# Kernel optimization log

Measured on AMD Instinct MI355X. Metric: run time of the kernel, lower is better.

## Reference

```python
"""Hybrid bidirectional encoder trunk (DEPTH layers) applied to two request groups with shared weights.

Per layer: half-step SwiGLU -> parallel gated token mixers (FNet-style 2-D DFT channel groups | bidirectional
multi-scale retention, chunkwise form) merged by per-channel sigmoid gates and one output projection ->
cross-attention (4 heads) into 256 memory tokens -> half-step SwiGLU. Final RMSNorm.

Inputs:  x_prompt (BATCH, SEQ, D_MODEL), x_sample (DEC_BATCH, DEC_SEQ, D_MODEL),
         mem_prompt (BATCH, 256, D_MODEL), mem_sample (DEC_BATCH, 256, D_MODEL), weights stacked over DEPTH.
Outputs: (y_prompt (BATCH, SEQ, D_MODEL), y_sample (DEC_BATCH, DEC_SEQ, D_MODEL)).
"""
import jax, jax.numpy as jnp
from jax import lax

D_MODEL = 1024
BATCH = 8
SEQ = 2048
DEPTH = 4
DEC_BATCH = 1
DEC_SEQ = 16384

N_MEM = 256
D_FF = 2816
FOURIER_GROUPS = 4
FOURIER_GROUP_DIM = 128
FOURIER_WIDTH = FOURIER_GROUPS * FOURIER_GROUP_DIM
RET_HEADS = 4
RET_DK = 128
RET_DV = 256
RET_QK_WIDTH = RET_HEADS * RET_DK
RET_V_WIDTH = RET_HEADS * RET_DV
RET_CHUNK = 128
N_BRANCHES = 2
IN_WIDTH = FOURIER_WIDTH + 2 * RET_QK_WIDTH + 2 * RET_V_WIDTH + N_BRANCHES * D_MODEL
IN_SPLITS = (FOURIER_WIDTH,
             FOURIER_WIDTH + RET_QK_WIDTH,
             FOURIER_WIDTH + 2 * RET_QK_WIDTH,
             FOURIER_WIDTH + 2 * RET_QK_WIDTH + RET_V_WIDTH,
             FOURIER_WIDTH + 2 * RET_QK_WIDTH + 2 * RET_V_WIDTH)
XA_HEADS = 4
XA_HEAD_DIM = D_MODEL // XA_HEADS
ROPE_BASE = 10000.0
EPS = 1e-6


def rmsnorm(x, g):
    xf = x.astype(jnp.float32)
    y = xf * lax.rsqrt(jnp.mean(xf * xf, axis=-1, keepdims=True) + EPS)
    return (y * g.astype(jnp.float32)).astype(x.dtype)


def swiglu(h, w_in, w_out):
    gate, up = jnp.split(h @ w_in, 2, axis=-1)
    return (jax.nn.silu(gate) * up) @ w_out


def rotary(x, pos):
    d = x.shape[-1]
    half = d // 2
    inv = 1.0 / (ROPE_BASE ** (jnp.arange(half, dtype=jnp.float32) * 2.0 / d))
    ang = pos[:, None] * inv[None, :]
    cos = jnp.cos(ang)[None, :, None, :]
    sin = jnp.sin(ang)[None, :, None, :]
    x1, x2 = x[..., :half], x[..., half:]
    return jnp.concatenate([x1 * cos - x2 * sin, x2 * cos + x1 * sin], axis=-1)


def fourier_mix(hf):
    B, S, _ = hf.shape
    a = hf.astype(jnp.float32).reshape(B, S, FOURIER_GROUPS, FOURIER_GROUP_DIM)
    y = jnp.fft.fft2(a, axes=(1, 3), norm="ortho").real
    return y.reshape(B, S, FOURIER_WIDTH).astype(hf.dtype)


def retention_dir(q, k, v, log_gamma, strict):
    B, S, H, DK = q.shape
    DV = v.shape[-1]
    C = RET_CHUNK
    N = S // C
    qc = q.reshape(B, N, C, H, DK)
    kc = k.reshape(B, N, C, H, DK)
    vc = v.reshape(B, N, C, H, DV)
    idx = jnp.arange(C, dtype=jnp.float32)
    diff = idx[:, None] - idx[None, :]
    mask = (diff > 0) if strict else (diff >= 0)
    decay = jnp.where(mask[None], jnp.exp(log_gamma[:, None, None] * jnp.where(mask, diff, 0.0)[None]), 0.0)
    scores = jnp.einsum('bnchd,bnmhd->bnhcm', qc, kc) * decay[None, None]
    intra = jnp.einsum('bnhcm,bnmhe->bnche', scores, vc)
    xi = jnp.exp(log_gamma[None, :] * (idx[:, None] + 1.0))
    zeta = jnp.exp(log_gamma[None, :] * (C - 1.0 - idx[:, None]))
    g_chunk = jnp.exp(log_gamma * C)[None, :, None, None]
    upd = jnp.einsum('bnmhd,bnmhe->nbhde', kc * zeta[None, None, :, :, None], vc)

    def step(state, u):
        return g_chunk * state + u, state

    _, r_prev = lax.scan(step, jnp.zeros((B, H, DK, DV), jnp.float32), upd)
    cross = jnp.einsum('bnchd,nbhde->bnche', qc * xi[None, None, :, :, None], r_prev)
    return (intra + cross).reshape(B, S, H, DV)


def retention(hq, hk, hv, hg, decay_fwd, decay_bwd):
    B, S, _ = hq.shape
    pos = jnp.arange(S, dtype=jnp.float32)
    q = rotary(hq.astype(jnp.float32).reshape(B, S, RET_HEADS, RET_DK), pos)
    k = rotary(hk.astype(jnp.float32).reshape(B, S, RET_HEADS, RET_DK), pos) * (RET_DK ** -0.5)
    v = hv.astype(jnp.float32).reshape(B, S, RET_HEADS, RET_DV)
    lg_f = jax.nn.log_sigmoid(decay_fwd.astype(jnp.float32))
    lg_b = jax.nn.log_sigmoid(decay_bwd.astype(jnp.float32))
    y_f = retention_dir(q, k, v, lg_f, False)
    y_b = jnp.flip(retention_dir(jnp.flip(q, 1), jnp.flip(k, 1), jnp.flip(v, 1), lg_b, True), 1)
    y = y_f + y_b
    y = y * lax.rsqrt(jnp.mean(y * y, axis=-1, keepdims=True) + EPS)
    y = y.reshape(B, S, RET_V_WIDTH).astype(hg.dtype)
    return jax.nn.silu(hg) * y


def cross_attention(h, mem_n, wq, wkv, wo):
    B, S, _ = h.shape
    M = mem_n.shape[1]
    q = (h @ wq).reshape(B, S, XA_HEADS, XA_HEAD_DIM)
    k, v = jnp.split(mem_n @ wkv, 2, axis=-1)
    k = k.reshape(B, M, XA_HEADS, XA_HEAD_DIM)
    v = v.reshape(B, M, XA_HEADS, XA_HEAD_DIM)
    s = jnp.einsum('bshd,bmhd->bhsm', q, k).astype(jnp.float32) * (XA_HEAD_DIM ** -0.5)
    p = jax.nn.softmax(s, axis=-1).astype(v.dtype)
    o = jnp.einsum('bhsm,bmhd->bshd', p, v).reshape(B, S, D_MODEL)
    return o @ wo


def trunk(x, mem, ffn1_norm, ffn1_w_in, ffn1_w_out, mix_norm, mix_w_in, fourier_w, ret_decay_fwd,
          ret_decay_bwd, ret_w_out, mix_w_out, xa_norm, mem_norm, xa_wq, xa_wkv, xa_wo,
          ffn2_norm, ffn2_w_in, ffn2_w_out, final_norm):
    for l in range(DEPTH):
        x = x + 0.5 * swiglu(rmsnorm(x, ffn1_norm[l]), ffn1_w_in[l], ffn1_w_out[l])
        h = rmsnorm(x, mix_norm[l])
        hf, hq, hk, hv, hg, gates = jnp.split(h @ mix_w_in[l], IN_SPLITS, axis=-1)
        y_a = fourier_mix(hf) @ fourier_w[l]
        y_b = retention(hq, hk, hv, hg, ret_decay_fwd[l], ret_decay_bwd[l]) @ ret_w_out[l]
        g_a, g_b = jnp.split(jax.nn.sigmoid(gates), 2, axis=-1)
        x = x + (g_a * y_a + g_b * y_b) @ mix_w_out[l]
        x = x + cross_attention(rmsnorm(x, xa_norm[l]), rmsnorm(mem, mem_norm[l]), xa_wq[l], xa_wkv[l], xa_wo[l])
        x = x + 0.5 * swiglu(rmsnorm(x, ffn2_norm[l]), ffn2_w_in[l], ffn2_w_out[l])
    return rmsnorm(x, final_norm)


def setup_inputs(seed: int = 0) -> dict:
    key = jax.random.key(seed)
    ks = jax.random.split(key, 32)
    f32 = jnp.float32

    def w(k, shape, fan_in):
        return jax.random.normal(k, shape, f32) * (fan_in ** -0.5)

    def gain(k, shape):
        return 1.0 + 0.01 * jax.random.normal(k, shape, f32)

    base_logit = jnp.log(2.0 ** (5.0 + jnp.arange(RET_HEADS, dtype=f32)) - 1.0)
    return {
        "x_prompt": jax.random.normal(ks[0], (BATCH, SEQ, D_MODEL), f32),
        "x_sample": jax.random.normal(ks[1], (DEC_BATCH, DEC_SEQ, D_MODEL), f32),
        "mem_prompt": jax.random.normal(ks[2], (BATCH, N_MEM, D_MODEL), f32),
        "mem_sample": jax.random.normal(ks[3], (DEC_BATCH, N_MEM, D_MODEL), f32),
        "ffn1_norm": gain(ks[4], (DEPTH, D_MODEL)),
        "ffn1_w_in": w(ks[5], (DEPTH, D_MODEL, 2 * D_FF), D_MODEL),
        "ffn1_w_out": w(ks[6], (DEPTH, D_FF, D_MODEL), D_FF),
        "mix_norm": gain(ks[7], (DEPTH, D_MODEL)),
        "mix_w_in": w(ks[8], (DEPTH, D_MODEL, IN_WIDTH), D_MODEL),
        "fourier_w": w(ks[9], (DEPTH, FOURIER_WIDTH, D_MODEL), FOURIER_WIDTH),
        "ret_decay_fwd": base_logit[None, :] + 0.05 * jax.random.normal(ks[10], (DEPTH, RET_HEADS), f32),
        "ret_decay_bwd": base_logit[None, :] + 0.05 * jax.random.normal(ks[11], (DEPTH, RET_HEADS), f32),
        "ret_w_out": w(ks[12], (DEPTH, RET_V_WIDTH, D_MODEL), RET_V_WIDTH),
        "mix_w_out": w(ks[13], (DEPTH, D_MODEL, D_MODEL), D_MODEL),
        "xa_norm": gain(ks[14], (DEPTH, D_MODEL)),
        "mem_norm": gain(ks[15], (DEPTH, D_MODEL)),
        "xa_wq": w(ks[16], (DEPTH, D_MODEL, D_MODEL), D_MODEL),
        "xa_wkv": w(ks[17], (DEPTH, D_MODEL, 2 * D_MODEL), D_MODEL),
        "xa_wo": w(ks[18], (DEPTH, D_MODEL, D_MODEL), D_MODEL),
        "ffn2_norm": gain(ks[19], (DEPTH, D_MODEL)),
        "ffn2_w_in": w(ks[20], (DEPTH, D_MODEL, 2 * D_FF), D_MODEL),
        "ffn2_w_out": w(ks[21], (DEPTH, D_FF, D_MODEL), D_FF),
        "final_norm": gain(ks[22], (D_MODEL,)),
    }


def reference(x_prompt, x_sample, mem_prompt, mem_sample, ffn1_norm, ffn1_w_in, ffn1_w_out, mix_norm,
              mix_w_in, fourier_w, ret_decay_fwd, ret_decay_bwd, ret_w_out, mix_w_out, xa_norm, mem_norm,
              xa_wq, xa_wkv, xa_wo, ffn2_norm, ffn2_w_in, ffn2_w_out, final_norm):
    y_prompt = trunk(x_prompt, mem_prompt, ffn1_norm, ffn1_w_in, ffn1_w_out, mix_norm, mix_w_in, fourier_w,
                     ret_decay_fwd, ret_decay_bwd, ret_w_out, mix_w_out, xa_norm, mem_norm, xa_wq, xa_wkv,
                     xa_wo, ffn2_norm, ffn2_w_in, ffn2_w_out, final_norm)
    y_sample = trunk(x_sample, mem_sample, ffn1_norm, ffn1_w_in, ffn1_w_out, mix_norm, mix_w_in, fourier_w,
                     ret_decay_fwd, ret_decay_bwd, ret_w_out, mix_w_out, xa_norm, mem_norm, xa_wq, xa_wkv,
                     xa_wo, ffn2_norm, ffn2_w_in, ffn2_w_out, final_norm)
    return (y_prompt, y_sample)
```

## Files before the change

### kernel.hip

```cpp
#include <hip/hip_runtime.h>
#include <hip/hip_cooperative_groups.h>
#include <cstdio>
namespace cg = cooperative_groups;

#define LAS __attribute__((address_space(3)))
typedef unsigned short bf16_t;
typedef short bf16x8 __attribute__((ext_vector_type(8)));
typedef short s16x4 __attribute__((ext_vector_type(4)));
typedef float f32x4 __attribute__((ext_vector_type(4)));
typedef float f32x16 __attribute__((ext_vector_type(16)));
typedef unsigned u32x4 __attribute__((ext_vector_type(4)));
typedef unsigned u32x2 __attribute__((ext_vector_type(2)));

constexpr int T_TOK = 32768, DM = 1024, DFF = 2816, NMEMROWS = 2304;
constexpr size_t MiB = 1048576;
constexpr size_t OFF_TAB = 0;
constexpr size_t OFF_DFT = 8 * MiB;
constexpr size_t OFF_MEMB = OFF_DFT + 256 * 1024;
constexpr size_t OFF_RSS = OFF_MEMB + 4718592;
constexpr size_t OFF_XB = OFF_RSS + 2 * MiB;
constexpr size_t OFF_WB = OFF_XB + 64 * MiB;
constexpr size_t OFF_A = OFF_WB + 58 * MiB;
constexpr size_t OFF_S = OFF_A + 128 * MiB;
constexpr size_t OFF_B = OFF_S + 128 * MiB;
// ... 145 lines not shown
#undef PG8_SA
#undef PG8_SB
#undef PG8_STAGE
#undef PG8_LDA
#undef PG8_LDB
#undef PG8_MMA
#undef PG8_WAIT_V
#undef PG8_WAIT_L
#undef PG8_BAR
#undef PG8_SCHED
}
}
using pg8::Unit;
typedef f32x4 AccT[2][2][4][2];

struct EpiFfnIn {
  static constexpr bool PERM = true;
  const LAS float* RSL; bf16_t* H;
  __device__ __forceinline__ void operator()(const AccT& acc, const Unit& u, int ui, int wr, int wc, int fr, int fq) const {
#pragma unroll
    for (int ai = 0; ai < 2; ++ai)
#pragma unroll
      for (int m = 0; m < 4; ++m) {
        const int row = u.pm * 256 + ai * 128 + wr * 64 + m * 16 + fr; const float rs = RSL[ui * 256 + ai * 128 + wr * 64 + m * 16 + fr];
        f32x4 h0, h1;
#pragma unroll
        for (int i = 0; i < 4; ++i) { h0[i] = fsilu(acc[ai][0][m][0][i] * rs) * (acc[ai][1][m][0][i] * rs); h1[i] = fsilu(acc[ai][0][m][1][i] * rs) * (acc[ai][1][m][1][i] * rs); }
        *(u32x4*)(H + (size_t)row * DFF + u.pn * 128 + wc * 32 + fq * 8) = pack8(h0, h1);
      }
  }
};
struct EpiRes {
  static constexpr bool PERM = true;
  float* X; bf16_t* XB; float* RSS; float s;
  __device__ __forceinline__ void operator()(const AccT& acc, const Unit& u, int ui, int wr, int wc, int fr, int fq) const {
#pragma unroll
    for (int aim = 0; aim < 4; ++aim) {
      const int ai = aim >> 1, m0 = (aim & 1) * 2;
      f32x4 xa[4][2][2];
#pragma unroll
      for (int m = m0; m < m0 + 2; ++m)
#pragma unroll
        for (int bj = 0; bj < 2; ++bj) {
          const float* xp = X + (size_t)(u.pm * 256 + ai * 128 + wr * 64 + m * 16 + fr) * DM + u.pn * 256 + bj * 128 + wc * 32 + fq * 8;
          xa[m][bj][0] = *(const f32x4*)xp; xa[m][bj][1] = *(const f32x4*)(xp + 4);
        }
#pragma unroll
      for (int m = m0; m < m0 + 2; ++m) {
        const int row = u.pm * 256 + ai * 128 + wr * 64 + m * 16 + fr; float ss = 0.f;
#pragma unroll
        for (int bj = 0; bj < 2; ++bj) {
          const int col = u.pn * 256 + bj * 128 + wc * 32 + fq * 8;
          float* xp = X + (size_t)row * DM + col;
          const f32x4 y0 = xa[m][bj][0] + acc[ai][bj][m][0] * s, y1 = xa[m][bj][1] + acc[ai][bj][m][1] * s;
          *(f32x4*)xp = y0; *(f32x4*)(xp + 4) = y1;
          *(u32x4*)(XB + (size_t)row * DM + col) = pack8(y0, y1);
#pragma unroll
          for (int i = 0; i < 4; ++i) ss += y0[i] * y0[i] + y1[i] * y1[i];
        }
        ss += __shfl_xor(ss, 16); ss += __shfl_xor(ss, 32);
        if (fq == 0) RSS[(size_t)row * 16 + u.pn * 4 + wc] = ss;
      }
    }
  }
};
struct EpiM1 {
  static constexpr bool PERM = true;
  const LAS float* RSL; const float2* TAB; bf16_t* Z; bf16_t* Q; bf16_t* Kb; bf16_t* V;
  __device__ __forceinline__ void operator()(const AccT& acc, const Unit& u, int ui, int wr, int wc, int fr, int fq) const {
    const int pn = u.pn;
    if (pn < 4 || pn >= 8) {
      bf16_t* dst = pn < 4 ? Z : V; const int cb = (pn < 4 ? pn : pn - 8) * 256;
#pragma unroll
      for (int ai = 0; ai < 2; ++ai)
#pragma unroll
        for (int m = 0; m < 4; ++m) {
          const int row = u.pm * 256 + ai * 128 + wr * 64 + m * 16 + fr; const float rs = RSL[ui * 256 + ai * 128 + wr * 64 + m * 16 + fr];
#pragma unroll
          for (int bj = 0; bj < 2; ++bj)
            *(u32x4*)(dst + (size_t)row * 1024 + cb + bj * 128 + wc * 32 + fq * 8) = pack8(acc[ai][bj][m][0] * rs, acc[ai][bj][m][1] * rs);
        }
    } else {
      bf16_t* dst = pn < 6 ? Q : Kb; const int head = 2 * (pn < 6 ? pn - 4 : pn - 6) + (wc >> 1); const int d0 = 32 * (wc & 1) + 8 * fq;
#pragma unroll
      for (int aim = 0; aim < 4; ++aim) {
        const int ai = aim >> 1, m0 = (aim & 1) * 2;
        f32x4 tt[4][4];
#pragma unroll
        for (int m = m0; m < m0 + 2; ++m) {
// ... 160 lines not shown
      for (int c = 0; c < 128; ++c) {
        const int idx = (c * cc) & 127; const float w = ri ? -sinT[idx] : cosT[idx];
        a0 += lp[c] * w; a1 += lp[129 + c] * w; a2 += lp[2 * 129 + c] * w; a3 += lp[3 * 129 + c] * w;
        a4 += lp[4 * 129 + c] * w; a5 += lp[5 * 129 + c] * w; a6 += lp[6 * 129 + c] * w; a7 += lp[7 * 129 + c] * w;
      }
      const float sc = 0.08838834764831845f; const float* gp = gain + k0 + kh;
      f32x4 o0 = {a0 * sc * gp[0], a1 * sc * gp[1], a2 * sc * gp[2], a3 * sc * gp[3]}, o1 = {a4 * sc * gp[4], a5 * sc * gp[5], a6 * sc * gp[6], a7 * sc * gp[7]};
      *(u32x4*)(WM1 + (size_t)(ri * 512 + grp * 128 + cc) * 1024 + k0 + kh) = pack8(o0, o1); }
    __syncthreads();
  }
  tbase += 256;
}

template <int STAGE>
__device__ void dft_item(const bf16_t* __restrict__ src, bf16_t* __restrict__ dst, const bf16_t* __restrict__ Ct, const bf16_t* __restrict__ St,
                         int N, int lgN, int rowbase, int j, int chblk, int S, int N1, int N2, LAS unsigned char* lds) {
  const int tid = opaque_tid(), w = tid >> 6, l = tid & 63;
  const int CB = 8192 >> lgN, stride = CB * 4 + 64;
  const int lgcpr = 11 - lgN, cpr = 1 << lgcpr;
#pragma unroll
  for (int it = 0; it < 4; ++it) {
    const int q = tid + it * 512, n = q >> lgcpr, cq = q & (cpr - 1), part = cq >> (lgcpr - 1), cc = cq & ((cpr >> 1) - 1);
    const int irow = STAGE == 1 ? rowbase + N2 * n + j : rowbase + j * N2 + n;
    const u32x4 v = *(const u32x4*)(src + (size_t)irow * 1024 + part * 512 + chblk * CB + cc * 8);
    *(LAS u32x4*)(lds + n * stride + (part * CB + cc * 8) * 2) = v;
  }
  __syncthreads();
  const int kts = N >> 5, kt = w & (kts - 1), chsub = w >> (lgN - 5);
  const int i16 = l & 15, q4 = i16 >> 2, p4 = i16 & 3, G1 = (l >> 4) & 1, h = l >> 5;
  const unsigned colre = (unsigned)(chsub * 32 + 16 * G1 + 4 * p4) * 2u, colim = colre + (unsigned)CB * 2u;
  const int kout = kt * 32 + (l & 31);
  f32x16 a0 = {}, a1 = {}, a2 = {};
  const int nks = N >> 4;
  for (int ks = 0; ks < nks; ++ks) {
    const unsigned rlo = (unsigned)(16 * ks + 8 * h + q4) * stride, rhi = rlo + 4u * stride;
    const bf16x8 Ar = tr_frag(lds, rlo + colre, rhi + colre), Ai = tr_frag(lds, rlo + colim, rhi + colim);
    const bf16x8 Bc = *(const bf16x8*)(Ct + kout * N + 16 * ks + 8 * h), Bs = *(const bf16x8*)(St + kout * N + 16 * ks + 8 * h);
    a0 = mfma32(Ar, Bc, a0); a0 = mfma32(Ai, Bs, a0);
    if (STAGE == 1) { a1 = mfma32(Ai, Bc, a1); a2 = mfma32(Ar, Bs, a2); }
  }
  const int chb = chblk * CB + chsub * 32 + 4 * h;
  if (STAGE == 1) {
    const int mm = (j * kout) & (S - 1); const float fr = (float)mm / (float)S;
    const float c = __builtin_amdgcn_cosf(fr), s = __builtin_amdgcn_sinf(fr);
    const size_t orow = (size_t)(rowbase + kout * N2 + j) * 1024;
#pragma unroll
    for (int g = 0; g < 4; ++g) {
      float re[4], im[4];
#pragma unroll
      for (int i = 0; i < 4; ++i) { const float yr = a0[4 * g + i], yi = a1[4 * g + i] - a2[4 * g + i]; re[i] = yr * c + yi * s; im[i] = yi * c - yr * s; }
      *(u32x2*)(dst + orow + chb + 8 * g) = pack4(re[0], re[1], re[2], re[3]);
      *(u32x2*)(dst + orow + 512 + chb + 8 * g) = pack4(im[0], im[1], im[2], im[3]);
    }
  } else {
    const size_t orow = (size_t)(rowbase + j + N1 * kout) * 512;
#pragma unroll
    for (int g = 0; g < 4; ++g) *(u32x2*)(dst + orow + chb + 8 * g) = pack4(a0[4 * g], a0[4 * g + 1], a0[4 * g + 2], a0[4 * g + 3]);
  }
  __syncthreads();
}
template <int STAGE>
__device__ void dft_phase(const bf16_t* src, bf16_t* dst, const bf16_t* DT, LAS unsigned char* lds) {
  for (int it = blockIdx.x; it < 2048; it += gridDim.x) {
    if (it < 1024) dft_item<STAGE>(src, dst, DT + DT_C128, DT + DT_S128, 128, 7, 16384, it >> 3, it & 7, 16384, 128, 128, lds);
    else {
      const int r = it - 1024, b = r >> 7, rr = r & 127;
      if (STAGE == 1) dft_item<STAGE>(src, dst, DT + DT_C32, DT + DT_S32, 32, 5, b * 2048, rr >> 1, rr & 1, 2048, 32, 64, lds);
      else dft_item<STAGE>(src, dst, DT + DT_C64, DT + DT_S64, 64, 6, b * 2048, rr >> 2, rr & 3, 2048, 32, 64, lds);
    }
  }
}

// ... 25 lines not shown
    for (int dt = 0; dt < 4; ++dt) {
      const bf16x8 Af = tr_frag(lds, OKF + r * KS + dt * 64 + cofs, OKF + (r + 4) * KS + dt * 64 + cofs);
      const bf16x8 Ab = tr_frag(lds, OKB + r * KS + dt * 64 + cofs, OKB + (r + 4) * KS + dt * 64 + cofs);
      af[dt] = mfma32(Af, Bv, af[dt]); ab[dt] = mfma32(Ab, Bv, ab[dt]);
    }
  }
  const size_t ob = ((size_t)(cidx * 4 + head) * 256 + w * 32 + (l & 31)) * 128 + 4 * h;
#pragma unroll
  for (int dt = 0; dt < 4; ++dt)
#pragma unroll
    for (int g = 0; g < 4; ++g) {
      *(u32x2*)(STf + ob + dt * 32 + 8 * g) = pack4(af[dt][4 * g], af[dt][4 * g + 1], af[dt][4 * g + 2], af[dt][4 * g + 3]);
      *(u32x2*)(STb + ob + dt * 32 + 8 * g) = pack4(ab[dt][4 * g], ab[dt][4 * g + 1], ab[dt][4 * g + 2], ab[dt][4 * g + 3]);
    }
  __syncthreads();
}
__device__ void ret_scan_seq(bf16_t* __restrict__ ST, int c0, int nch, int sub  , float lg, bool bwd) {
  const float g = expf(lg * 128.f);
  bf16_t* base = ST + (size_t)c0 * 131072 + (size_t)sub * 2048 + opaque_tid() * 4;
  float s0 = 0.f, s1 = 0.f, s2 = 0.f, s3 = 0.f;
  for (int cb = 0; cb < nch; cb += 8) {
    u32x2 u[8];
#pragma unroll
    for (int i = 0; i < 8; ++i) { const int c = bwd ? nch - 1 - (cb + i) : cb + i; u[i] = *(const u32x2*)(base + (size_t)c * 131072); }
#pragma unroll
    for (int i = 0; i < 8; ++i) { const int c = bwd ? nch - 1 - (cb + i) : cb + i;
      *(u32x2*)(base + (size_t)c * 131072) = pack4(s0, s1, s2, s3);
      s0 = g * s0 + bf_lo(u[i][0]); s1 = g * s1 + bf_hi(u[i][0]); s2 = g * s2 + bf_lo(u[i][1]); s3 = g * s3 + bf_hi(u[i][1]); }
  }
}
__device__ void ret_out_item(const bf16_t* __restrict__ Qb, const bf16_t* __restrict__ Kb, bf16_t* Vb, const bf16_t* __restrict__ STf, const bf16_t* __restrict__ STb,
                             int cidx, int head, float lgf2, float lgb2, LAS unsigned char* lds) {
  const int tid = opaque_tid(), w = tid >> 6, l = tid & 63; const int row0 = cidx * 128;
  constexpr unsigned VS = 576, ORED = 73728;
#pragma unroll
  for (int it = 0; it < 8; ++it) { const int q = tid + it * 512, j = q >> 5, c = q & 31;
    *(LAS u32x4*)(lds + j * VS + c * 16) = *(const u32x4*)(Vb + (size_t)(row0 + j) * 1024 + head * 256 + c * 8); }
  __syncthreads();
  const int ib = w & 3, eh = w >> 2, il = l & 31, h = l >> 5;
  const int i16 = l & 15, q4 = i16 >> 2, p4 = i16 & 3, G1 = (l >> 4) & 1;
  const int iloc = ib * 32 + il;
  bf16x8 qf[8];
  { const bf16_t* qp = Qb + (size_t)(row0 + iloc) * 512 + head * 128 + 8 * h;
#pragma unroll
    for (int ks = 0; ks < 8; ++ks) qf[ks] = *(const bf16x8*)(qp + 16 * ks); }
  bf16x8 pf[4][2];
#pragma unroll
  for (int jt = 0; jt < 4; ++jt) {
    f32x16 a = {};
    const bf16_t* kp = Kb + (size_t)(row0 + jt * 32 + il) * 512 + head * 128 + 8 * h;
#pragma unroll
    for (int ks = 0; ks < 8; ++ks) a = mfma32(*(const bf16x8*)(kp + 16 * ks), qf[ks], a);
    u32x4 p0, p1;
#pragma unroll
    for (int r = 0; r < 16; r += 2) {
      float v[2];
#pragma unroll
      for (int e = 0; e < 2; ++e) { const int jl = jt * 32 + ((r + e) & 3) + 8 * ((r + e) >> 2) + 4 * h; const int dd = iloc - jl;
        const float dec = dd >= 0 ? __builtin_amdgcn_exp2f(lgf2 * (float)dd) : __builtin_amdgcn_exp2f(lgb2 * (float)(-dd)); v[e] = a[r + e] * dec; }
      const unsigned pk = cvt_pk_bf16(v[0], v[1]);
      if (r < 8) p0[r >> 1] = pk; else p1[(r - 8) >> 1] = pk;
    }
    pf[jt][0] = (bf16x8)p0; pf[jt][1] = (bf16x8)p1;
  }
  f32x16 acc[4];
#pragma unroll
  for (int i = 0; i < 4; ++i) acc[i] = (f32x16){};
  const unsigned cofs = (unsigned)(eh * 128 + 16 * G1 + 4 * p4) * 2u;
#pragma unroll
  for (int jt = 0; jt < 4; ++jt)
#pragma unroll
    for (int s = 0; s < 2; ++s) {
      const unsigned r = (unsigned)(jt * 32 + 16 * s + 4 * h + q4);
#pragma unroll
      for (int et = 0; et < 4; ++et) acc[et] = mfma32(tr_frag(lds, r * VS + et * 64 + cofs, (r + 8) * VS + et * 64 + cofs), pf[jt][s], acc[et]);
    }
#pragma unroll
  for (int dir = 0; dir < 2; ++dir) {
    const float xi = dir ? __builtin_amdgcn_exp2f(lgb2 * (float)(128 - iloc)) : __builtin_amdgcn_exp2f(lgf2 * (float)(iloc + 1));
    const bf16_t* sp = (dir ? STb : STf) + ((size_t)(cidx * 4 + head) * 256 + eh * 128 + il) * 128 + 8 * h;
#pragma unroll
    for (int ks = 0; ks < 8; ++ks) {
      const bf16x8 sq = scale_frag(qf[ks], xi);
#pragma unroll
      for (int et = 0; et < 4; ++et) acc[et] = mfma32(*(const bf16x8*)(sp + (size_t)et * 32 * 128 + 16 * ks), sq, acc[et]);
    }
  }
  float ss = 0.f;
#pragma unroll
  for (int et = 0; et < 4; ++et)
#pragma unroll
    for (int r = 0; r < 16; ++r) ss += acc[et][r] * acc[et][r];
  ss += __shfl_xor(ss, 32);
  LAS float* red = (LAS float*)(lds + ORED);
  if (h == 0) red[eh * 128 + iloc] = ss;
  __syncthreads();
  const float rn = rsqrtf((red[iloc] + red[128 + iloc]) * (1.f / 256.f) + 1e-6f);
  bf16_t* op = Vb + (size_t)(row0 + iloc) * 1024 + head * 256 + eh * 128 + 4 * h;
#pragma unroll
  for (int et = 0; et < 4; ++et)
#pragma unroll
    for (int g = 0; g < 4; ++g)
      *(u32x2*)(op + et * 32 + 8 * g) = pack4(acc[et][4 * g] * rn, acc[et][4 * g + 1] * rn, acc[et][4 * g + 2] * rn, acc[et][4 * g + 3] * rn);
  __syncthreads();
}

__device__ void attn_item(const bf16_t* __restrict__ QX, const bf16_t* __restrict__ KV, bf16_t* __restrict__ O, int tt, int head, LAS unsigned char* lds) {
  const int tid = opaque_tid(), w = tid >> 6, l = tid & 63; const int row0 = tt * 256; const int b = tt < 64 ? (tt >> 3) : 8; const int mrow0 = b * 256;
  constexpr unsigned KS = 528, VS = 576;
#pragma unroll 4
  for (int it = 0; it < 16; ++it) { const int q = tid + it * 512, m = q >> 5, c = q & 31;
    *(LAS u32x4*)(lds + m * KS + c * 16) = *(const u32x4*)(KV + (size_t)(mrow0 + m) * 2048 + head * 256 + c * 8); }
  __syncthreads();
  const int il = l & 31, h = l >> 5, i16 = l & 15, q4 = i16 >> 2, p4 = i16 & 3, G1 = (l >> 4) & 1;
  const int row = row0 + w * 32 + il;
  bf16x8 pf[8][2];
  float mxp = -3.0e38f, sum = 0.f;
  const bf16_t* qp = QX + (size_t)row * 1024 + head * 256 + 8 * h;
#pragma unroll
  for (int hf = 0; hf < 2; ++hf) {
    f32x16 sc[4];
#pragma unroll
    for (int i = 0; i < 4; ++i) sc[i] = (f32x16){};
#pragma unroll 2
    for (int ks = 0; ks < 16; ++ks) {
      const bf16x8 B = *(const bf16x8*)(qp + 16 * ks);
#pragma unroll
      for (int mt = 0; mt < 4; ++mt) sc[mt] = mfma32(*(const LAS bf16x8*)(lds + ((hf * 4 + mt) * 32 + il) * KS + (16 * ks + 8 * h) * 2), B, sc[mt]);
    }
    float mx = mxp;
#pragma unroll
    for (int mt = 0; mt < 4; ++mt)
#pragma unroll
      for (int r = 0; r < 16; ++r) mx = fmaxf(mx, sc[mt][r]);
    mx = fmaxf(mx, __shfl_xor(mx, 32));
    if (hf == 1) { const float f = __builtin_amdgcn_exp2f((mxp - mx) * 1.4426950408889634f); sum *= f;
#pragma unroll
      for (int mt = 0; mt < 4; ++mt) { pf[mt][0] = scale_frag(pf[mt][0], f); pf[mt][1] = scale_frag(pf[mt][1], f); } }
#pragma unroll
    for (int mt = 0; mt < 4; ++mt) {
      u32x4 p0, p1;
#pragma unroll
      for (int r = 0; r < 16; r += 2) {
        const float e0 = __builtin_amdgcn_exp2f((sc[mt][r] - mx) * 1.4426950408889634f), e1 = __builtin_amdgcn_exp2f((sc[mt][r + 1] - mx) * 1.4426950408889634f);
        sum += e0 + e1; const unsigned pk = cvt_pk_bf16(e0, e1);
        if (r < 8) p0[r >> 1] = pk; else p1[(r - 8) >> 1] = pk;
      }
      pf[hf * 4 + mt][0] = (bf16x8)p0; pf[hf * 4 + mt][1] = (bf16x8)p1;
    }
    mxp = mx;
  }
  sum += __shfl_xor(sum, 32);
  const float inv = __builtin_amdgcn_rcpf(sum);
  __builtin_amdgcn_sched_barrier(0);
  __syncthreads();
  __builtin_amdgcn_sched_barrier(0);
#pragma unroll 4
// ... 73 lines not shown
    if (old + 1u == (gen + 1u) * nloc) {
      __builtin_amdgcn_fence(__ATOMIC_RELEASE, "agent");
      asm volatile("s_waitcnt vmcnt(0)" ::: "memory");
      const unsigned og = xb_add(&bar[XB_TOP], 1u);
      const unsigned tg = og / nx;
      if (og + 1u == (tg + 1u) * nx) xb_add(&bar[XB_TOPGEN], 1u);
      else XB_SPIN(xb_ld(&bar[XB_TOPGEN]) == tg, bar);
      __builtin_amdgcn_fence(__ATOMIC_ACQUIRE, "agent");
      xb_add(&bar[XB_XGEN(b.x)], 1u);
      asm volatile("s_waitcnt vmcnt(0)" ::: "memory");
    } else {
      XB_SPIN(xb_ld(&bar[XB_XGEN(b.x)]) == gen, bar);
      __builtin_amdgcn_fence(__ATOMIC_ACQUIRE, "agent");
      asm volatile("s_waitcnt vmcnt(0)" ::: "memory");
    }
  }
  __syncthreads();
}

__global__ void __launch_bounds__(512, 2) mega(Params p) {
  cg::grid_group grid = cg::this_grid();
  extern __shared__ __attribute__((aligned(16))) unsigned char smem_raw[];
  LAS unsigned char* lds = (LAS unsigned char*)smem_raw;
  float* ltf = (float*)smem_raw;
  const int tid = opaque_tid(), G = gridDim.x, wv = tid >> 6, lane = tid & 63;
  unsigned char* ws = p.ws;
  float2* TAB = (float2*)(ws + OFF_TAB); bf16_t* DT = (bf16_t*)(ws + OFF_DFT); bf16_t* MEMB = (bf16_t*)(ws + OFF_MEMB);
  float* RSS = (float*)(ws + OFF_RSS); bf16_t* XB = (bf16_t*)(ws + OFF_XB); bf16_t* WB = (bf16_t*)(ws + OFF_WB);
  bf16_t* RA = (bf16_t*)(ws + OFF_A); bf16_t* RS = (bf16_t*)(ws + OFF_S); bf16_t* RB = (bf16_t*)(ws + OFF_B);
  bf16_t* Zb = RA; bf16_t* Y1 = RA + 32 * MiB; bf16_t* GATES = RA; bf16_t* HID = RA; bf16_t* QX = RA; bf16_t* Ob = RA + 32 * MiB;
  bf16_t* STf = RS; bf16_t* STb = RS + 32 * MiB;
  bf16_t* Qb = RB; bf16_t* Kb = RB + 16 * MiB; bf16_t* Vb = RB + 32 * MiB; bf16_t* Fb = RB + 64 * MiB; bf16_t* Ub = RB; bf16_t* KVb = RB + 32 * MiB;
  float* X = p.X;
  const LAS float* RSL = (const LAS float*)(lds + 131072);
  volatile LAS unsigned* xst = (volatile LAS unsigned*)(lds + 163824);
  if (threadIdx.x < 4) xst[threadIdx.x] = 0u;
  __syncthreads();
  const XcdBarrier xb = xcd_barrier_post((unsigned*)(ws + WS_NEED), xst);

  for (int r = blockIdx.x * 8 + wv; r < T_TOK; r += G * 8) {
    const float* src = r < 16384 ? p.in[0] + (size_t)r * DM : p.in[1] + (size_t)(r - 16384) * DM;
    float ss = 0.f;
#pragma unroll
    for (int k = 0; k < 4; ++k) { const f32x4 v = *(const f32x4*)(src + k * 256 + lane * 4);
      *(f32x4*)(X + (size_t)r * DM + k * 256 + lane * 4) = v; *(u32x2*)(XB + (size_t)r * DM + k * 256 + lane * 4) = pack4(v[0], v[1], v[2], v[3]);
      ss += v[0] * v[0] + v[1] * v[1] + v[2] * v[2] + v[3] * v[3]; }
#pragma unroll
    for (int o = 32; o; o >>= 1) ss += __shfl_xor(ss, o);
    if (lane < 16) RSS[(size_t)r * 16 + lane] = lane == 0 ? ss : 0.f;
  }
  for (int r = blockIdx.x * 8 + wv; r < NMEMROWS; r += G * 8) {
    const float* src = r < 2048 ? p.in[2] + (size_t)r * DM : p.in[3] + (size_t)(r - 2048) * DM;
    f32x4 v0 = *(const f32x4*)(src + lane * 4), v1 = *(const f32x4*)(src + 256 + lane * 4), v2 = *(const f32x4*)(src + 512 + lane * 4), v3 = *(const f32x4*)(src + 768 + lane * 4);
    float ss = 0.f;
#pragma unroll
    for (int i = 0; i < 4; ++i) ss += v0[i] * v0[i] + v1[i] * v1[i] + v2[i] * v2[i] + v3[i] * v3[i];
#pragma unroll
    for (int o = 32; o; o >>= 1) ss += __shfl_xor(ss, o);
    const float rs = rsqrtf(ss * (1.f / 1024.f) + 1e-6f);
    bf16_t* mp = MEMB + (size_t)r * DM + lane * 4;
    *(u32x2*)(mp) = pack4(v0[0] * rs, v0[1] * rs, v0[2] * rs, v0[3] * rs); *(u32x2*)(mp + 256) = pack4(v1[0] * rs, v1[1] * rs, v1[2] * rs, v1[3] * rs);
    *(u32x2*)(mp + 512) = pack4(v2[0] * rs, v2[1] * rs, v2[2] * rs, v2[3] * rs); *(u32x2*)(mp + 768) = pack4(v3[0] * rs, v3[1] * rs, v3[2] * rs, v3[3] * rs);
  }
  for (int i = blockIdx.x * 512 + tid; i < 16384 * 64; i += G * 512) {
    const int s = i >> 6, d = i & 63;
    const float e = (float)d * 2.0f / 128.0f; const float inv = 1.0f / powf(10000.0f, e); const float ang = (float)s * inv;
    const double a = (double)ang * 0.15915494309189535; const double fr = a - rint(a);
    const float f = (float)fr;
    TAB[i] = make_float2(__builtin_amdgcn_cosf(f), __builtin_amdgcn_sinf(f));
  }
  for (int i = blockIdx.x * 512 + tid; i < 16384 + 4096 + 1024; i += G * 512) {
    int N, k, n, oc, os;
    if (i < 16384) { N = 128; k = i >> 7; n = i & 127; oc = DT_C128 + i; os = DT_S128 + i; }
    else if (i < 20480) { const int q = i - 16384; N = 64; k = q >> 6; n = q & 63; oc = DT_C64 + q; os = DT_S64 + q; }
    else { const int q = i - 20480; N = 32; k = q >> 5; n = q & 31; oc = DT_C32 + q; os = DT_S32 + q; }
    const float fr = (float)((k * n) & (N - 1)) / (float)N; const float sc = rsqrtf((float)N);
    const unsigned pk = cvt_pk_bf16(__builtin_amdgcn_cosf(fr) * sc, __builtin_amdgcn_sinf(fr) * sc);
    DT[oc] = (bf16_t)(pk & 0xffffu); DT[os] = (bf16_t)(pk >> 16);
  }

  for (int layer = 0; layer < 4; ++layer) {
    {
      int tb = 0;
      const float* g1 = p.in[4] + layer * DM; const float* gm = p.in[7] + layer * DM; const float* gx = p.in[14] + layer * DM;
      const float* gmem = p.in[15] + layer * DM; const float* g2 = p.in[19] + layer * DM;
      const float* wmix = p.in[8] + (size_t)layer * 1024 * 5632;
      prep_tiles(p.in[5] + (size_t)layer * 1024 * 5632, 5632, WB + W_1I, 1024, 5632, g1, 1.f, 1, 0, tb, ltf);
      prep_tiles(p.in[6] + (size_t)layer * DFF * 1024, 1024, WB + W_1O, DFF, 1024, nullptr, 1.f, 0, 0, tb, ltf);
      prep_zfold(wmix, gm, WB + W_M1, tb, ltf);
      prep_tiles(wmix, 5632, WB + W_M1 + (size_t)1024 * 1024, 1024, 512, gm, 1.f, 2, 512, tb, ltf);
      prep_tiles(wmix, 5632, WB + W_M1 + (size_t)1536 * 1024, 1024, 512, gm, 0.08838834764831845f, 2, 1024, tb, ltf);
      prep_tiles(wmix, 5632, WB + W_M1 + (size_t)2048 * 1024, 1024, 1024, gm, 1.f, 0, 1536, tb, ltf);
      prep_tiles(wmix, 5632, WB + W_M2, 1024, 3072, gm, 1.f, 0, 2560, tb, ltf);
      prep_tiles(p.in[9] + (size_t)layer * 512 * 1024, 1024, WB + W_F, 512, 1024, nullptr, 1.f, 0, 0, tb, ltf);
      prep_tiles(p.in[12] + (size_t)layer * 1024 * 1024, 1024, WB + W_R, 1024, 1024, nullptr, 1.f, 0, 0, tb, ltf);
      prep_tiles(p.in[13] + (size_t)layer * 1024 * 1024, 1024, WB + W_MO, 1024, 1024, nullptr, 1.f, 0, 0, tb, ltf);
      prep_tiles(p.in[16] + (size_t)layer * 1024 * 1024, 1024, WB + W_Q, 1024, 1024, gx, 1.f, 0, 0, tb, ltf);
      prep_tiles(p.in[17] + (size_t)layer * 1024 * 2048, 2048, WB + W_KV, 1024, 2048, gmem, 1.f, 0, 0, tb, ltf);
      prep_tiles(p.in[18] + (size_t)layer * 1024 * 1024, 1024, WB + W_O, 1024, 1024, nullptr, 1.f, 0, 0, tb, ltf);
      prep_tiles(p.in[20] + (size_t)layer * 1024 * 5632, 5632, WB + W_2I, 1024, 5632, g2, 1.f, 1, 0, tb, ltf);
      prep_tiles(p.in[21] + (size_t)layer * DFF * 1024, 1024, WB + W_2O, DFF, 1024, nullptr, 1.f, 0, 0, tb, ltf);
    }
    if (p.ws == nullptr) grid.sync();
    xcd_barrier(xb);
    run_gemm(lds, XB, WB + W_1I, T_TOK, 5632, 1024, EpiFfnIn{RSL, HID}, RSS);
    xcd_barrier(xb);
    run_gemm(lds, HID, WB + W_1O, T_TOK, 1024, DFF, EpiRes{X, XB, RSS, 0.5f});
    xcd_barrier(xb);
    run_gemm(lds, XB, WB + W_M1, T_TOK, 3072, 1024, EpiM1{RSL, TAB, Zb, Qb, Kb, Vb}, RSS);
    xcd_barrier(xb);
    float lgf2[4], lgb2[4], lgf[4], lgb[4];
#pragma unroll
    for (int hh = 0; hh < 4; ++hh) { lgf[hh] = log_sigmoid(p.in[10][layer * 4 + hh]); lgb[hh] = log_sigmoid(p.in[11][layer * 4 + hh]);
      lgf2[hh] = lgf[hh] * 1.4426950408889634f; lgb2[hh] = lgb[hh] * 1.4426950408889634f; }
    dft_phase<1>(Zb, Y1, DT, lds);
    for (int it = blockIdx.x; it < 1024; it += G) { const int hh = it & 3; ret_state_item(Kb, Vb, STf, STb, it >> 2, hh, sel4(lgf2, hh), sel4(lgb2, hh), lds); }
    xcd_barrier(xb);
    dft_phase<2>(Y1, Fb, DT, lds);
    for (int it = blockIdx.x; it < 256; it += G) {
      if (it < 128) { const int dir = it >> 6, sub = it & 63, hh = sub >> 4; ret_scan_seq(dir ? STb : STf, 128, 128, sub, dir ? sel4(lgb, hh) : sel4(lgf, hh), dir); }
      else for (int k = 0; k < 8; ++k) { const int r = (it - 128) * 8 + k, b = r >> 7, dir = (r >> 6) & 1, sub = r & 63, hh = sub >> 4;
        ret_scan_seq(dir ? STb : STf, b * 16, 16, sub, dir ? sel4(lgb, hh) : sel4(lgf, hh), dir); }
    }
    xcd_barrier(xb);
    for (int it = blockIdx.x; it < 1024; it += G) { const int hh = it & 3; ret_out_item(Qb, Kb, Vb, STf, STb, it >> 2, hh, sel4(lgf2, hh), sel4(lgb2, hh), lds); }
    xcd_barrier(xb);
    run_gemm(lds, XB, WB + W_M2, T_TOK, 3072, 1024, EpiM2{RSL, Vb, GATES}, RSS);
    xcd_barrier(xb);
    run_gemm(lds, Fb, WB + W_F, T_TOK, 1024, 512, EpiComb<0>{GATES, Ub});
    run_gemm(lds, Vb, WB + W_R, T_TOK, 1024, 1024, EpiComb<1>{GATES, Ub});
    xcd_barrier(xb);
    run_gemm(lds, Ub, WB + W_MO, T_TOK, 1024, 1024, EpiRes{X, XB, RSS, 1.0f});
    xcd_barrier(xb);
    run_gemm(lds, XB, WB + W_Q, T_TOK, 1024, 1024, EpiPlain<true>{RSL, QX, 1024, 0.0625f}, RSS);
    run_gemm(lds, MEMB, WB + W_KV, NMEMROWS, 2048, 1024, EpiPlain<false>{RSL, KVb, 2048, 1.0f});
    xcd_barrier(xb);
    for (int it = blockIdx.x; it < 512; it += G) attn_item(QX, KVb, Ob, it >> 2, it & 3, lds);
    xcd_barrier(xb);
    run_gemm(lds, Ob, WB + W_O, T_TOK, 1024, 1024, EpiRes{X, XB, RSS, 1.0f});
    xcd_barrier(xb);
    run_gemm(lds, XB, WB + W_2I, T_TOK, 5632, 1024, EpiFfnIn{RSL, HID}, RSS);
    xcd_barrier(xb);
    run_gemm(lds, HID, WB + W_2O, T_TOK, 1024, DFF, EpiRes{X, XB, RSS, 0.5f});
    xcd_barrier(xb);
  }
  const int tidf = opaque_tid(), wvf = tidf >> 6, lanef = tidf & 63;
  for (int r = blockIdx.x * 8 + wvf; r < T_TOK; r += G * 8) {
    const float rs = row_rstd(RSS, r);
#pragma unroll
    for (int k = 0; k < 4; ++k) { float* xp = X + (size_t)r * DM + k * 256 + lanef * 4; const f32x4 g = *(const f32x4*)(p.in[22] + k * 256 + lanef * 4);
      *(f32x4*)xp = *(const f32x4*)xp * rs * g; }
  }
}

extern "C" void kernel_launch(void* const* d_in, const int* in_sizes, int n_in, void* d_out, int out_size, void* d_ws, size_t ws_size, hipStream_t stream) {
  constexpr size_t kDynLds = 163840;
  static int grid_blocks = 0;
  if (!grid_blocks) {
    (void)hipFuncSetAttribute((const void*)mega, hipFuncAttributeMaxDynamicSharedMemorySize, (int)kDynLds);
    int dev = 0, cus = 0, per_cu = 0;
    (void)hipGetDevice(&dev);
    (void)hipDeviceGetAttribute(&cus, hipDeviceAttributeMultiprocessorCount, dev);
    (void)hipOccupancyMaxActiveBlocksPerMultiprocessor(&per_cu, mega, 512, kDynLds);
    grid_blocks = cus > 0 ? cus : 256;
    if (per_cu < 1) fprintf(stderr, "occupancy query returned %d\n", per_cu);
  }
  if (ws_size < WS_NEED + 16384) { fprintf(stderr, "workspace too small: %zu < %zu\n", ws_size, (size_t)WS_NEED); return; }
  (void)hipMemsetAsync((unsigned char*)d_ws + WS_NEED, 0, XCD_BAR_WORDS * 4, stream);
  Params p{};
  for (int i = 0; i < 23; ++i) p.in[i] = (const float*)d_in[i];
  p.X = (float*)d_out; p.ws = (unsigned char*)d_ws;
  void* args[] = {&p};
  hipError_t e = hipLaunchCooperativeKernel((void*)mega, dim3(grid_blocks), dim3(512), args, kDynLds, stream);
  if (e != hipSuccess) fprintf(stderr, "cooperative launch failed: %s (grid %d)\n", hipGetErrorString(e), grid_blocks);
}
```

Before: 10.61 ms.

## Store residual as bf16 hi/lo pair and prefetch operands in DFT and retention kernels

The fp32 residual stream is replaced by a bf16 high part (the existing XB) plus a bf16 low residual stored in the X buffer. Residual epilogues therefore read and write 4 bytes per element instead of 8 plus 2, which cuts memory traffic in every residual GEMM epilogue. The change also batches the DFT twiddle loads ahead of the MFMA loop and stages Q/K tiles into LDS in the retention output item. It further batches the state-fragment loads in that item and deepens unrolling in attention. The hi+lo split keeps roughly 16 mantissa bits, slightly fewer than fp32, and on the final layer the low part is written into the RB scratch, which the closing norm reads.

```diff
diff --git a/kernel.hip b/kernel.hip
--- a/kernel.hip
+++ b/kernel.hip
@@ -201,29 +201,35 @@
 };
 struct EpiRes {
   static constexpr bool PERM = true;
-  float* X; bf16_t* XB; float* RSS; float s;
+  bf16_t* XB; const bf16_t* XLi; bf16_t* XLo; float* RSS; float s;
   __device__ __forceinline__ void operator()(const AccT& acc, const Unit& u, int ui, int wr, int wc, int fr, int fq) const {
 #pragma unroll
     for (int aim = 0; aim < 4; ++aim) {
       const int ai = aim >> 1, m0 = (aim & 1) * 2;
-      f32x4 xa[4][2][2];
+      u32x4 xh[4][2], xl[4][2];
 #pragma unroll
       for (int m = m0; m < m0 + 2; ++m)
 #pragma unroll
         for (int bj = 0; bj < 2; ++bj) {
-          const float* xp = X + (size_t)(u.pm * 256 + ai * 128 + wr * 64 + m * 16 + fr) * DM + u.pn * 256 + bj * 128 + wc * 32 + fq * 8;
-          xa[m][bj][0] = *(const f32x4*)xp; xa[m][bj][1] = *(const f32x4*)(xp + 4);
+          const size_t o = (size_t)(u.pm * 256 + ai * 128 + wr * 64 + m * 16 + fr) * DM + u.pn * 256 + bj * 128 + wc * 32 + fq * 8;
+          xh[m][bj] = *(const u32x4*)(XB + o); xl[m][bj] = *(const u32x4*)(XLi + o);
         }
 #pragma unroll
       for (int m = m0; m < m0 + 2; ++m) {
         const int row = u.pm * 256 + ai * 128 + wr * 64 + m * 16 + fr; float ss = 0.f;
 #pragma unroll
         for (int bj = 0; bj < 2; ++bj) {
-          const int col = u.pn * 256 + bj * 128 + wc * 32 + fq * 8;
-          float* xp = X + (size_t)row * DM + col;
-          const f32x4 y0 = xa[m][bj][0] + acc[ai][bj][m][0] * s, y1 = xa[m][bj][1] + acc[ai][bj][m][1] * s;
-          *(f32x4*)xp = y0; *(f32x4*)(xp + 4) = y1;
-          *(u32x4*)(XB + (size_t)row * DM + col) = pack8(y0, y1);
+          const size_t o = (size_t)row * DM + u.pn * 256 + bj * 128 + wc * 32 + fq * 8;
+          const u32x4 h4 = xh[m][bj], l4 = xl[m][bj];
+          f32x4 y0, y1;
+#pragma unroll
+          for (int i = 0; i < 2; ++i) { y0[2 * i] = bf_lo(h4[i]) + bf_lo(l4[i]); y0[2 * i + 1] = bf_hi(h4[i]) + bf_hi(l4[i]); y1[2 * i] = bf_lo(h4[2 + i]) + bf_lo(l4[2 + i]); y1[2 * i + 1] = bf_hi(h4[2 + i]) + bf_hi(l4[2 + i]); }
+          y0 += acc[ai][bj][m][0] * s; y1 += acc[ai][bj][m][1] * s;
+          const u32x4 nh = pack8(y0, y1);
+          f32x4 r0, r1;
+#pragma unroll
+          for (int i = 0; i < 2; ++i) { r0[2 * i] = y0[2 * i] - bf_lo(nh[i]); r0[2 * i + 1] = y0[2 * i + 1] - bf_hi(nh[i]); r1[2 * i] = y1[2 * i] - bf_lo(nh[2 + i]); r1[2 * i + 1] = y1[2 * i + 1] - bf_hi(nh[2 + i]); }
+          *(u32x4*)(XB + o) = nh; *(u32x4*)(XLo + o) = pack8(r0, r1);
 #pragma unroll
           for (int i = 0; i < 4; ++i) ss += y0[i] * y0[i] + y1[i] * y1[i];
         }
@@ -450,12 +456,15 @@
   const int kout = kt * 32 + (l & 31);
   f32x16 a0 = {}, a1 = {}, a2 = {};
   const int nks = N >> 4;
-  for (int ks = 0; ks < nks; ++ks) {
+  bf16x8 Bc[8], Bs[8];
+#pragma unroll
+  for (int ks = 0; ks < 8; ++ks) if (ks < nks) { Bc[ks] = *(const bf16x8*)(Ct + kout * N + 16 * ks + 8 * h); Bs[ks] = *(const bf16x8*)(St + kout * N + 16 * ks + 8 * h); }
+#pragma unroll
+  for (int ks = 0; ks < 8; ++ks) if (ks < nks) {
     const unsigned rlo = (unsigned)(16 * ks + 8 * h + q4) * stride, rhi = rlo + 4u * stride;
     const bf16x8 Ar = tr_frag(lds, rlo + colre, rhi + colre), Ai = tr_frag(lds, rlo + colim, rhi + colim);
-    const bf16x8 Bc = *(const bf16x8*)(Ct + kout * N + 16 * ks + 8 * h), Bs = *(const bf16x8*)(St + kout * N + 16 * ks + 8 * h);
-    a0 = mfma32(Ar, Bc, a0); a0 = mfma32(Ai, Bs, a0);
-    if (STAGE == 1) { a1 = mfma32(Ai, Bc, a1); a2 = mfma32(Ar, Bs, a2); }
+    a0 = mfma32(Ar, Bc[ks], a0); a0 = mfma32(Ai, Bs[ks], a0);
+    if (STAGE == 1) { a1 = mfma32(Ai, Bc[ks], a1); a2 = mfma32(Ar, Bs[ks], a2); }
   }
   const int chb = chblk * CB + chsub * 32 + 4 * h;
   if (STAGE == 1) {
@@ -547,25 +556,27 @@
 __device__ void ret_out_item(const bf16_t* __restrict__ Qb, const bf16_t* __restrict__ Kb, bf16_t* Vb, const bf16_t* __restrict__ STf, const bf16_t* __restrict__ STb,
                              int cidx, int head, float lgf2, float lgb2, LAS unsigned char* lds) {
   const int tid = opaque_tid(), w = tid >> 6, l = tid & 63; const int row0 = cidx * 128;
-  constexpr unsigned VS = 576, ORED = 73728;
+  constexpr unsigned VS = 576, ORED = 73728, QS = 272, OQ = 74752, OK = 74752 + 34816;
 #pragma unroll
   for (int it = 0; it < 8; ++it) { const int q = tid + it * 512, j = q >> 5, c = q & 31;
     *(LAS u32x4*)(lds + j * VS + c * 16) = *(const u32x4*)(Vb + (size_t)(row0 + j) * 1024 + head * 256 + c * 8); }
+#pragma unroll
+  for (int it = 0; it < 4; ++it) { const int q = tid + it * 512, j = q >> 4, c = q & 15;
+    *(LAS u32x4*)(lds + OQ + j * QS + c * 16) = *(const u32x4*)(Qb + (size_t)(row0 + j) * 512 + head * 128 + c * 8);
+    *(LAS u32x4*)(lds + OK + j * QS + c * 16) = *(const u32x4*)(Kb + (size_t)(row0 + j) * 512 + head * 128 + c * 8); }
   __syncthreads();
   const int ib = w & 3, eh = w >> 2, il = l & 31, h = l >> 5;
   const int i16 = l & 15, q4 = i16 >> 2, p4 = i16 & 3, G1 = (l >> 4) & 1;
   const int iloc = ib * 32 + il;
   bf16x8 qf[8];
-  { const bf16_t* qp = Qb + (size_t)(row0 + iloc) * 512 + head * 128 + 8 * h;
-#pragma unroll
-    for (int ks = 0; ks < 8; ++ks) qf[ks] = *(const bf16x8*)(qp + 16 * ks); }
+#pragma unroll
+  for (int ks = 0; ks < 8; ++ks) qf[ks] = *(const LAS bf16x8*)(lds + OQ + iloc * QS + (16 * ks + 8 * h) * 2);
   bf16x8 pf[4][2];
 #pragma unroll
   for (int jt = 0; jt < 4; ++jt) {
     f32x16 a = {};
-    const bf16_t* kp = Kb + (size_t)(row0 + jt * 32 + il) * 512 + head * 128 + 8 * h;
-#pragma unroll
-    for (int ks = 0; ks < 8; ++ks) a = mfma32(*(const bf16x8*)(kp + 16 * ks), qf[ks], a);
+#pragma unroll
+    for (int ks = 0; ks < 8; ++ks) a = mfma32(*(const LAS bf16x8*)(lds + OK + (jt * 32 + il) * QS + (16 * ks + 8 * h) * 2), qf[ks], a);
     u32x4 p0, p1;
 #pragma unroll
     for (int r = 0; r < 16; r += 2) {
@@ -595,10 +606,18 @@
     const float xi = dir ? __builtin_amdgcn_exp2f(lgb2 * (float)(128 - iloc)) : __builtin_amdgcn_exp2f(lgf2 * (float)(iloc + 1));
     const bf16_t* sp = (dir ? STb : STf) + ((size_t)(cidx * 4 + head) * 256 + eh * 128 + il) * 128 + 8 * h;
 #pragma unroll
-    for (int ks = 0; ks < 8; ++ks) {
-      const bf16x8 sq = scale_frag(qf[ks], xi);
-#pragma unroll
-      for (int et = 0; et < 4; ++et) acc[et] = mfma32(*(const bf16x8*)(sp + (size_t)et * 32 * 128 + 16 * ks), sq, acc[et]);
+    for (int kp = 0; kp < 4; ++kp) {
+      bf16x8 sf[2][4];
+#pragma unroll
+      for (int k2 = 0; k2 < 2; ++k2)
+#pragma unroll
+        for (int et = 0; et < 4; ++et) sf[k2][et] = *(const bf16x8*)(sp + (size_t)et * 32 * 128 + 16 * (2 * kp + k2));
+#pragma unroll
+      for (int k2 = 0; k2 < 2; ++k2) {
+        const bf16x8 sq = scale_frag(qf[2 * kp + k2], xi);
+#pragma unroll
+        for (int et = 0; et < 4; ++et) acc[et] = mfma32(sf[k2][et], sq, acc[et]);
+      }
     }
   }
   float ss = 0.f;
@@ -637,7 +656,7 @@
     f32x16 sc[4];
 #pragma unroll
     for (int i = 0; i < 4; ++i) sc[i] = (f32x16){};
-#pragma unroll 2
+#pragma unroll 4
     for (int ks = 0; ks < 16; ++ks) {
       const bf16x8 B = *(const bf16x8*)(qp + 16 * ks);
 #pragma unroll
@@ -777,6 +796,7 @@
   bf16_t* STf = RS; bf16_t* STb = RS + 32 * MiB;
   bf16_t* Qb = RB; bf16_t* Kb = RB + 16 * MiB; bf16_t* Vb = RB + 32 * MiB; bf16_t* Fb = RB + 64 * MiB; bf16_t* Ub = RB; bf16_t* KVb = RB + 32 * MiB;
   float* X = p.X;
+  bf16_t* XL = (bf16_t*)p.X;
   const LAS float* RSL = (const LAS float*)(lds + 131072);
   volatile LAS unsigned* xst = (volatile LAS unsigned*)(lds + 163824);
   if (threadIdx.x < 4) xst[threadIdx.x] = 0u;
@@ -788,7 +808,9 @@
     float ss = 0.f;
 #pragma unroll
     for (int k = 0; k < 4; ++k) { const f32x4 v = *(const f32x4*)(src + k * 256 + lane * 4);
-      *(f32x4*)(X + (size_t)r * DM + k * 256 + lane * 4) = v; *(u32x2*)(XB + (size_t)r * DM + k * 256 + lane * 4) = pack4(v[0], v[1], v[2], v[3]);
+      const u32x2 hi = pack4(v[0], v[1], v[2], v[3]);
+      *(u32x2*)(XB + (size_t)r * DM + k * 256 + lane * 4) = hi;
+      *(u32x2*)(XL + (size_t)r * DM + k * 256 + lane * 4) = pack4(v[0] - bf_lo(hi[0]), v[1] - bf_hi(hi[0]), v[2] - bf_lo(hi[1]), v[3] - bf_hi(hi[1]));
       ss += v[0] * v[0] + v[1] * v[1] + v[2] * v[2] + v[3] * v[3]; }
 #pragma unroll
     for (int o = 32; o; o >>= 1) ss += __shfl_xor(ss, o);
@@ -850,7 +872,7 @@
     xcd_barrier(xb);
     run_gemm(lds, XB, WB + W_1I, T_TOK, 5632, 1024, EpiFfnIn{RSL, HID}, RSS);
     xcd_barrier(xb);
-    run_gemm(lds, HID, WB + W_1O, T_TOK, 1024, DFF, EpiRes{X, XB, RSS, 0.5f});
+    run_gemm(lds, HID, WB + W_1O, T_TOK, 1024, DFF, EpiRes{XB, XL, XL, RSS, 0.5f});
     xcd_barrier(xb);
     run_gemm(lds, XB, WB + W_M1, T_TOK, 3072, 1024, EpiM1{RSL, TAB, Zb, Qb, Kb, Vb}, RSS);
     xcd_barrier(xb);
@@ -875,26 +897,28 @@
     run_gemm(lds, Fb, WB + W_F, T_TOK, 1024, 512, EpiComb<0>{GATES, Ub});
     run_gemm(lds, Vb, WB + W_R, T_TOK, 1024, 1024, EpiComb<1>{GATES, Ub});
     xcd_barrier(xb);
-    run_gemm(lds, Ub, WB + W_MO, T_TOK, 1024, 1024, EpiRes{X, XB, RSS, 1.0f});
+    run_gemm(lds, Ub, WB + W_MO, T_TOK, 1024, 1024, EpiRes{XB, XL, XL, RSS, 1.0f});
     xcd_barrier(xb);
     run_gemm(lds, XB, WB + W_Q, T_TOK, 1024, 1024, EpiPlain<true>{RSL, QX, 1024, 0.0625f}, RSS);
     run_gemm(lds, MEMB, WB + W_KV, NMEMROWS, 2048, 1024, EpiPlain<false>{RSL, KVb, 2048, 1.0f});
     xcd_barrier(xb);
     for (int it = blockIdx.x; it < 512; it += G) attn_item(QX, KVb, Ob, it >> 2, it & 3, lds);
     xcd_barrier(xb);
-    run_gemm(lds, Ob, WB + W_O, T_TOK, 1024, 1024, EpiRes{X, XB, RSS, 1.0f});
+    run_gemm(lds, Ob, WB + W_O, T_TOK, 1024, 1024, EpiRes{XB, XL, XL, RSS, 1.0f});
     xcd_barrier(xb);
     run_gemm(lds, XB, WB + W_2I, T_TOK, 5632, 1024, EpiFfnIn{RSL, HID}, RSS);
     xcd_barrier(xb);
-    run_gemm(lds, HID, WB + W_2O, T_TOK, 1024, DFF, EpiRes{X, XB, RSS, 0.5f});
+    run_gemm(lds, HID, WB + W_2O, T_TOK, 1024, DFF, EpiRes{XB, XL, layer == 3 ? RB : XL, RSS, 0.5f});
     xcd_barrier(xb);
   }
   const int tidf = opaque_tid(), wvf = tidf >> 6, lanef = tidf & 63;
   for (int r = blockIdx.x * 8 + wvf; r < T_TOK; r += G * 8) {
     const float rs = row_rstd(RSS, r);
 #pragma unroll
-    for (int k = 0; k < 4; ++k) { float* xp = X + (size_t)r * DM + k * 256 + lanef * 4; const f32x4 g = *(const f32x4*)(p.in[22] + k * 256 + lanef * 4);
-      *(f32x4*)xp = *(const f32x4*)xp * rs * g; }
+    for (int k = 0; k < 4; ++k) { const size_t o = (size_t)r * DM + k * 256 + lanef * 4; const f32x4 g = *(const f32x4*)(p.in[22] + k * 256 + lanef * 4);
+      const u32x2 hi = *(const u32x2*)(XB + o), lo = *(const u32x2*)(RB + o);
+      f32x4 v = {bf_lo(hi[0]) + bf_lo(lo[0]), bf_hi(hi[0]) + bf_hi(lo[0]), bf_lo(hi[1]) + bf_lo(lo[1]), bf_hi(hi[1]) + bf_hi(lo[1])};
+      *(f32x4*)(X + o) = v * rs * g; }
   }
 }
 
```

After: 10.32 ms. -2.8%, faster.
